# Kernel optimization log

Hardware: AMD Instinct MI355X
Metric: run time of the kernel (lower is better)

Reference implementation:

```python
"""Two layers of a hybrid bidirectional encoder trunk applied to two request groups with shared weights.

Inputs:
  x_prompt (BATCH, SEQ, D_MODEL), x_sample (DEC_BATCH, DEC_SEQ, D_MODEL)
  per-layer weights stacked on a leading DEPTH axis.
Outputs:
  (y_prompt (BATCH, SEQ, D_MODEL), y_sample (DEC_BATCH, DEC_SEQ, D_MODEL))

Each layer: x + RMSNorm_post(W_o( sum_b sigmoid(m_b) * P_b(branch_b * silu(g_b)) )), where all
branch inputs, SiLU gates and merge gates come from ONE projection of RMSNorm_pre(x):
  A: 2-D neighbourhood attention on a (ROWS x GRID_W) token grid, window min(8,ROWS) x 16, clamped
     at borders, learned per-head 2-D relative position bias.
  B: FNet mixing: real part of the 2-D DFT over (positions, group channels) per channel group.
  C: Conformer convolution module: GLU -> centred depthwise conv (width 31) -> LayerNorm -> swish,
     with its final pointwise projection being the branch projection P_C.
"""
import jax, jax.numpy as jnp
from jax import lax
import numpy as np

D_MODEL = 1024
BATCH = 32
SEQ = 2048
DEPTH = 2
DEC_BATCH = 4
DEC_SEQ = 8192

GRID_W = 64
WIN_R = 8
WIN_C = 16
NA_HEADS = 8
NA_HEAD_DIM = 64
NA_WIDTH = NA_HEADS * NA_HEAD_DIM
FT_GROUPS = 4
FT_GROUP_DIM = 64
FT_WIDTH = FT_GROUPS * FT_GROUP_DIM
CV_WIDTH = 256
CV_KERNEL = 31
NORM_EPS = 1e-6
NEG_INF = -1e30
SPLIT_SIZES = (NA_WIDTH, NA_WIDTH, NA_WIDTH, NA_WIDTH,
               FT_WIDTH, FT_WIDTH,
               CV_WIDTH, CV_WIDTH, CV_WIDTH,
               D_MODEL, D_MODEL, D_MODEL)
D_IN = sum(SPLIT_SIZES)


def rms_norm(x, g):
    x32 = x.astype(jnp.float32)
    y = x32 * lax.rsqrt(jnp.mean(x32 * x32, axis=-1, keepdims=True) + NORM_EPS)
    return (y * g.astype(jnp.float32)).astype(x.dtype)


def layer_norm(x, g, b):
    x32 = x.astype(jnp.float32)
    mu = jnp.mean(x32, axis=-1, keepdims=True)
    xc = x32 - mu
    var = jnp.mean(xc * xc, axis=-1, keepdims=True)
    y = xc * lax.rsqrt(var + NORM_EPS) * g.astype(jnp.float32) + b.astype(jnp.float32)
    return y.astype(x.dtype)


def neighbourhood_attention(q, k, v, rel_pos_bias):
    b, l = q.shape[0], q.shape[1]
    rows = l // GRID_W
    wr = min(WIN_R, rows)
    qg = q.reshape(b, rows, GRID_W, NA_HEADS, NA_HEAD_DIM) * (NA_HEAD_DIM ** -0.5)
    kg = k.reshape(b, rows, GRID_W, NA_HEADS, NA_HEAD_DIM)
    vg = v.reshape(b, rows, GRID_W, NA_HEADS, NA_HEAD_DIM)
    col = jnp.arange(GRID_W)
    c_start = jnp.clip(col - WIN_C // 2, 0, GRID_W - WIN_C)
    col_valid = (col[None, :] >= c_start[:, None]) & (col[None, :] < c_start[:, None] + WIN_C)
    dc_idx = jnp.clip(col[None, :] - col[:, None] + WIN_C - 1, 0, 2 * WIN_C - 2)
    bias_c = rel_pos_bias[:, :, dc_idx]

    def row_block(r):
        r_start = jnp.clip(r - wr // 2, 0, rows - wr)
        k_blk = lax.dynamic_slice_in_dim(kg, r_start, wr, axis=1)
        v_blk = lax.dynamic_slice_in_dim(vg, r_start, wr, axis=1)
        q_row = lax.dynamic_index_in_dim(qg, r, axis=1, keepdims=False)
        dr_idx = r_start + jnp.arange(wr) - r + WIN_R - 1
        bias = jnp.take(bias_c, dr_idx, axis=1).transpose(0, 2, 1, 3)
        s = jnp.einsum('bqhd,bikhd->bhqik', q_row, k_blk).astype(jnp.float32)
        s = s + bias[None].astype(jnp.float32)
        s = jnp.where(col_valid[None, None, :, None, :], s, NEG_INF)
        p = jax.nn.softmax(s.reshape(b, NA_HEADS, GRID_W, wr * GRID_W), axis=-1)
        p = p.reshape(b, NA_HEADS, GRID_W, wr, GRID_W).astype(v.dtype)
        return jnp.einsum('bhqik,bikhd->bqhd', p, v_blk)

    out = lax.map(row_block, jnp.arange(rows))
    return out.transpose(1, 0, 2, 3, 4).reshape(b, l, NA_WIDTH)


def fourier_mix(u):
    b, l, _ = u.shape
    ug = u.reshape(b, l, FT_GROUPS, FT_GROUP_DIM).astype(jnp.float32)
    f = jnp.fft.fft2(ug, axes=(1, 3), norm="ortho").real
    return f.reshape(b, l, FT_WIDTH).astype(u.dtype)


def conformer_conv(u_val, u_glu_gate, dw_w, dw_b, ln_g, ln_b):
    h = u_val * jax.nn.sigmoid(u_glu_gate)
    h = lax.conv_general_dilated(
        h, dw_w.astype(h.dtype)[:, None, :], window_strides=(1,),
        padding=[(CV_KERNEL // 2, CV_KERNEL // 2)],
        dimension_numbers=('NWC', 'WIO', 'NWC'), feature_group_count=CV_WIDTH) + dw_b
    return jax.nn.silu(layer_norm(h, ln_g, ln_b))


def encoder_layer(x, pre_g, post_g, w_in, rpb, dw_w, dw_b, cn_g, cn_b, w_a, w_b, w_c, w_o):
    b, l, _ = x.shape
    h = rms_norm(x, pre_g)
    z = h @ w_in
    split_pts = np.cumsum(SPLIT_SIZES)[:-1].tolist()
    (q, k, v, gate_a, u_b, gate_b, c_val, c_glu, gate_c,
     merge_a, merge_b, merge_c) = jnp.split(z, split_pts, axis=-1)
    heads = lambda t: t.reshape(b, l, NA_HEADS, NA_HEAD_DIM)
    y_a = neighbourhood_attention(heads(q), heads(k), heads(v), rpb) * jax.nn.silu(gate_a)
    y_b = fourier_mix(u_b) * jax.nn.silu(gate_b)
    y_c = conformer_conv(c_val, c_glu, dw_w, dw_b, cn_g, cn_b) * jax.nn.silu(gate_c)
    merged = (jax.nn.sigmoid(merge_a) * (y_a @ w_a)
              + jax.nn.sigmoid(merge_b) * (y_b @ w_b)
              + jax.nn.sigmoid(merge_c) * (y_c @ w_c))
    return x + rms_norm(merged @ w_o, post_g)


def setup_inputs(seed: int = 0) -> dict:
    key = jax.random.key(seed)
    ks = jax.random.split(key, 16)
    f32 = jnp.float32
    nrm = lambda k, shape, scale: (jax.random.normal(k, shape, f32) * scale).astype(f32)
    return {
        "x_prompt": nrm(ks[0], (BATCH, SEQ, D_MODEL), 1.0),
        "x_sample": nrm(ks[1], (DEC_BATCH, DEC_SEQ, D_MODEL), 1.0),
        "pre_norm_g": 1.0 + nrm(ks[2], (DEPTH, D_MODEL), 0.05),
        "post_norm_g": 1.0 + nrm(ks[3], (DEPTH, D_MODEL), 0.05),
        "w_in": nrm(ks[4], (DEPTH, D_MODEL, D_IN), D_MODEL ** -0.5),
        "rel_pos_bias": nrm(ks[5], (DEPTH, NA_HEADS, 2 * WIN_R - 1, 2 * WIN_C - 1), 0.5),
        "c_dw_w": nrm(ks[6], (DEPTH, CV_KERNEL, CV_WIDTH), CV_KERNEL ** -0.5),
        "c_dw_b": nrm(ks[7], (DEPTH, CV_WIDTH), 0.02),
        "c_norm_g": 1.0 + nrm(ks[8], (DEPTH, CV_WIDTH), 0.05),
        "c_norm_b": nrm(ks[9], (DEPTH, CV_WIDTH), 0.02),
        "w_a_out": nrm(ks[10], (DEPTH, NA_WIDTH, D_MODEL), NA_WIDTH ** -0.5),
        "w_b_out": nrm(ks[11], (DEPTH, FT_WIDTH, D_MODEL), FT_WIDTH ** -0.5),
        "w_c_out": nrm(ks[12], (DEPTH, CV_WIDTH, D_MODEL), CV_WIDTH ** -0.5),
        "w_o": nrm(ks[13], (DEPTH, D_MODEL, D_MODEL), D_MODEL ** -0.5),
    }


def reference(x_prompt, x_sample, pre_norm_g, post_norm_g, w_in, rel_pos_bias, c_dw_w, c_dw_b,
              c_norm_g, c_norm_b, w_a_out, w_b_out, w_c_out, w_o):
    y_prompt = x_prompt
    y_sample = x_sample
    for i in range(DEPTH):
        params = (pre_norm_g[i], post_norm_g[i], w_in[i], rel_pos_bias[i], c_dw_w[i], c_dw_b[i],
                  c_norm_g[i], c_norm_b[i], w_a_out[i], w_b_out[i], w_c_out[i], w_o[i])
        y_prompt = encoder_layer(y_prompt, *params)
        y_sample = encoder_layer(y_sample, *params)
    return (y_prompt, y_sample)
```

## Files before the change

### kernel.hip

```cpp
#include <hip/hip_runtime.h>
#include <hip/hip_cooperative_groups.h>
#include <cstdio>
#include <cstdint>
namespace cg = cooperative_groups;

#ifndef MK_ONE_LAUNCH
#define MK_ONE_LAUNCH 1
#endif

#ifndef PH_MASK
#define PH_MASK 0xFFFF
#endif
#define PHON(k) (((PH_MASK) >> (k)) & 1)
#define LAS __attribute__((address_space(3)))
typedef unsigned short bf16_t;
typedef short bf16x8 __attribute__((ext_vector_type(8)));
typedef short s16x4 __attribute__((ext_vector_type(4)));
typedef float f32x4 __attribute__((ext_vector_type(4)));
typedef unsigned u32x4 __attribute__((ext_vector_type(4)));
typedef unsigned u32x2 __attribute__((ext_vector_type(2)));

constexpr int DM = 1024;
constexpr int MP = 65536;
constexpr int MTOK = 98304;
constexpr int DIN = 6400;
constexpr int NG1 = 2560;
constexpr int ZMW = 1536;
constexpr int NYQ = 49152;
constexpr float EPS = 1e-6f;

constexpr size_t MiB = 1u << 20;
constexpr size_t WS_WIN = 0;
constexpr size_t WS_WG = 10 * MiB;
constexpr size_t WS_WM = 14 * MiB;
constexpr size_t WS_WA = 26 * MiB;
constexpr size_t WS_WB = 28 * MiB;
constexpr size_t WS_WC = 29 * MiB;
constexpr size_t WS_WO = 30 * MiB;
constexpr size_t WS_T = 34 * MiB;
constexpr size_t WS_RS = 35 * MiB;
constexpr size_t WS_SS = 35 * MiB + 512 * 1024;
constexpr size_t WS_XB = 36 * MiB;
constexpr size_t WS_ZM = 228 * MiB;
constexpr size_t WS_ZT = 516 * MiB;
constexpr size_t WS_YQ = 708 * MiB;
constexpr size_t WS_Y = 804 * MiB;
constexpr size_t WS_END = 996 * MiB;

constexpr int NWAVES = 8;
constexpr int LDS_BYTES = 163840;

__device__ __forceinline__ unsigned f2bf(float f) { unsigned u = __builtin_bit_cast(unsigned, f); return (u + 0x7fffu + ((u >> 16) & 1u)) >> 16; }
__device__ __forceinline__ unsigned pk2(float lo, float hi) { unsigned r; asm("v_cvt_pk_bf16_f32 %0, %1, %2" : "=v"(r) : "v"(lo), "v"(hi)); return r; }
__device__ __forceinline__ float bf2f(unsigned b) { return __builtin_bit_cast(float, b << 16); }
__device__ __forceinline__ float bflo(unsigned w) { return __builtin_bit_cast(float, w << 16); }
__device__ __forceinline__ float bfhi(unsigned w) { return __builtin_bit_cast(float, w & 0xffff0000u); }
__device__ __forceinline__ float sigmoidf_(float x) { return __builtin_amdgcn_rcpf(1.0f + __expf(-x)); }
__device__ __forceinline__ float siluf_(float x) { return x * __builtin_amdgcn_rcpf(1.0f + __expf(-x)); }
__device__ __forceinline__ float wave_sum(float v) {
#pragma unroll
    for (int o = 1; o < 64; o <<= 1) v += __shfl_xor(v, o);
    return v;
}
#define LDS_WAIT() asm volatile("s_waitcnt lgkmcnt(0)" ::: "memory")
#define GAS __attribute__((address_space(1)))

namespace pg8 {
constexpr int BM = 256, BK = 64, HALF = 128, HTB = HALF * BK * 2, STAGE_BYTES = 8 * HTB, NXCD = 8, WGM = 8;
__device__ __forceinline__ int lds_byte(int r, int c) { const int st = (r >> 4) * 2 + (c >> 5), rr = r & 15, cc = c & 31, ob = rr * 64 + cc * 2; return st * 1024 + (ob ^ (((ob >> 9) & 1) << 5)); }
__device__ __forceinline__ void stage_rc(int b, int& R, int& C) { const int st = b / 1024, sb = b % 1024, swz = sb ^ (((sb >> 9) & 1) << 5); R = (st >> 1) * 16 + swz / 64; C = (st & 1) * 32 + (swz % 64) / 2; }

__device__ __forceinline__ int perm32(int rho) { const int n = rho >> 4, i = rho & 15; return 8 * (i >> 2) + 4 * n + (i & 3); }
struct Unit { int pm, pn; };
struct Gemm { const bf16_t* A; const bf16_t* Bt; int M, N, K, lda, ldb; };

struct StaticOrder {
    int nM, nN, nwg, G, c;
    __device__ __forceinline__ void init(int M, int N, int G_, int c_) { nM = M / BM; nN = N / BM; nwg = nM * nN; G = G_; c = c_; }
    __device__ __forceinline__ bool next(int i, Unit& u) const {
// ... 151 lines not shown
        const size_t hAc = (size_t)HALF * lda * 2;
        for (int t = 0; t < nt; t += 2) {
            const bool last = (t == nt - 2);
            const char* a1 = cA + (size_t)(t + 1) * kstep;
            const char* a2 = last ? nA : cA + (size_t)(t + 2) * kstep; const char* b2 = last ? nB : cB + (size_t)(t + 2) * kstep;
            const int lda2 = last ? ldan : lda, ldb2 = last ? ldbn : ldb;
            const size_t hA2 = (size_t)HALF * lda2 * 2, hB2 = (size_t)HALF * ldb2 * 2;
            const char* a3 = a2 + kstep; const char* b3 = b2 + kstep;
            PG8_LDB(B0, 0, 0); PG8_LDB(B1, 0, 1); PG8_SCHED; PG8_LDA(At, 0, 0); PG8_STAGE(PG8_SA(1, 1), a1 + hAc, lda);
            PG8_WAIT_V(8); PG8_WAIT_L(0); PG8_BAR; PG8_MMA(0, 0, At, B0); PG8_MMA(0, 1, At, B1); PG8_BAR; PG8_SCHED;
            PG8_LDA(At, 0, 1); PG8_STAGEB(PG8_SB(0, 0), b2, ldb2); PG8_STAGEB(PG8_SB(0, 1), b2 + hB2, ldb2); PG8_STAGE(PG8_SA(0, 0), a2, lda2);
            PG8_WAIT_V(8); PG8_WAIT_L(0); PG8_BAR; PG8_MMA(1, 0, At, B0); PG8_MMA(1, 1, At, B1); PG8_BAR; PG8_SCHED;
            PG8_LDB(B0, 1, 0); PG8_LDB(B1, 1, 1); PG8_SCHED; PG8_LDA(At, 1, 0); PG8_STAGE(PG8_SA(0, 1), a2 + hA2, lda2);
            PG8_WAIT_V(8); PG8_WAIT_L(0); PG8_BAR; PG8_MMA(0, 0, At, B0); PG8_MMA(0, 1, At, B1); PG8_BAR; PG8_SCHED;
            PG8_LDA(At, 1, 1); PG8_STAGEB(PG8_SB(1, 0), b3, ldb2); PG8_STAGEB(PG8_SB(1, 1), b3 + hB2, ldb2); PG8_STAGE(PG8_SA(1, 0), a3, lda2);
            PG8_WAIT_V(8); PG8_WAIT_L(0); PG8_BAR; PG8_MMA(1, 0, At, B0); PG8_MMA(1, 1, At, B1); PG8_BAR; PG8_SCHED;
        }
        if (wr == 0) PG8_BAR;
        E(acc, cur, wr, wc, fr, fq);
        if (!has_next) break;
#pragma unroll
        for (int a = 0; a < 2; ++a)
#pragma unroll
            for (int b = 0; b < 2; ++b)
#pragma unroll
                for (int m = 0; m < 4; ++m)
#pragma unroll
                    for (int n = 0; n < 2; ++n) acc[a][b][m][n] = (f32x4){0.f, 0.f, 0.f, 0.f};
        cur = nxt; cA = nA; cB = nB; lda = ldan; ldb = ldbn; nt = ntn; ++ui;
        if (wr == 1) PG8_BAR;
    }
    PG8_WAIT_V(0);
    PG8_BAR;
#undef PG8_SA
#undef PG8_SB
#undef PG8_STAGE
#undef PG8_STAGEB
#undef PG8_STAGE_X
#undef PG8_LDA
#undef PG8_LDB
#undef PG8_MMA
#undef PG8_WAIT_V
#undef PG8_WAIT_L
#undef PG8_BAR
#undef PG8_SCHED
}

#define EPI_ROWS_BEGIN  _Pragma("unroll") for (int ai = 0; ai < 2; ++ai) _Pragma("unroll") for (int m = 0; m < 4; ++m) { const int row = u.pm * BM + ai * HALF + wr * 64 + m * 16 + fr;
#define EPI_COLS_BEGIN  _Pragma("unroll") for (int bj = 0; bj < 2; ++bj) _Pragma("unroll") for (int n = 0; n < 2; ++n) { const int col = bj * HALF + wc * 32 + 8 * fq + 4 * n; f32x4 v = acc[ai][bj][m][n];
#define EPI_END } }
#define EPI_COLS8_BEGIN  _Pragma("unroll") for (int bj = 0; bj < 2; ++bj) { const int col = bj * HALF + wc * 32 + 8 * fq; const f32x4 v0 = acc[ai][bj][m][0], v1 = acc[ai][bj][m][1];

struct EpiG1 {
    const float* rs; bf16_t* ZM; bf16_t* ZT;
    __device__ __forceinline__ void operator()(const f32x4 (&acc)[2][2][4][2], const Unit& u, int wr, int wc, int fr, int fq) const {
        const int pn = u.pn;
        if (pn >= 4 && pn < 6) {
            const int d0 = (pn - 4) * 256;
            EPI_ROWS_BEGIN
            EPI_COLS_BEGIN
                GAS bf16_t* d = (GAS bf16_t*)ZT + ((size_t)(row >> 6) * 512 + d0 + col) * 64 + (row & 63);
                const unsigned w0 = pk2(v[0], v[1]), w1 = pk2(v[2], v[3]);
                d[0] = (bf16_t)w0; d[64] = (bf16_t)(w0 >> 16); d[128] = (bf16_t)w1; d[192] = (bf16_t)(w1 >> 16);
            EPI_END
        } else if (pn >= 6 && pn < 8) {
            const int j0 = (pn - 6) * 256;
            EPI_ROWS_BEGIN
            EPI_COLS_BEGIN
                GAS bf16_t* d = (GAS bf16_t*)ZT + (size_t)MTOK * 512 + ((size_t)(row >> 9) * 512 + j0 + col) * 512 + (row & 511);
                const unsigned w0 = pk2(v[0], v[1]), w1 = pk2(v[2], v[3]);
                d[0] = (bf16_t)w0; d[512] = (bf16_t)(w0 >> 16); d[1024] = (bf16_t)w1; d[1536] = (bf16_t)(w1 >> 16);
            EPI_END
        } else {
            const int cm = (pn < 4 ? pn : pn - 4) * 256;
            EPI_ROWS_BEGIN
            EPI_COLS8_BEGIN
                u32x4 w; w.x = pk2(v0[0], v0[1]); w.y = pk2(v0[2], v0[3]); w.z = pk2(v1[0], v1[1]); w.w = pk2(v1[2], v1[3]);
                *(GAS u32x4*)((GAS bf16_t*)ZM + (size_t)row * ZMW + cm + col) = w;
            EPI_END
        }
    }
};
struct EpiDFT {
    bf16_t* Y;
    __device__ __forceinline__ void operator()(const f32x4 (&acc)[2][2][4][2], const Unit& u, int wr, int wc, int fr, int fq) const {
        int tok0, R, q;
        if (u.pm < 128) { tok0 = (u.pm >> 2) * 2048; R = 4; q = u.pm & 3; } else { const int t = u.pm - 128; tok0 = MP + (t >> 4) * 8192; R = 16; q = t & 15; }
        EPI_ROWS_BEGIN const int p = row - u.pm * BM;
        EPI_COLS_BEGIN
            const int k0 = u.pn * BM + col;
            GAS bf16_t* d = (GAS bf16_t*)Y + (size_t)(tok0 + R * k0 + q) * DM + 512 + p;
            const unsigned w0 = pk2(v[0], v[1]), w1 = pk2(v[2], v[3]);
            d[0] = (bf16_t)w0; d[(size_t)R * DM] = (bf16_t)(w0 >> 16); d[(size_t)2 * R * DM] = (bf16_t)w1; d[(size_t)3 * R * DM] = (bf16_t)(w1 >> 16);
        EPI_END
    }
};
struct EpiG2 {
    const float* rs; bf16_t* Y;
    __device__ __forceinline__ void operator()(const f32x4 (&acc)[2][2][4][2], const Unit& u, int wr, int wc, int fr, int fq) const {
        EPI_ROWS_BEGIN
        EPI_COLS8_BEGIN
            GAS u32x4* p = (GAS u32x4*)((GAS bf16_t*)Y + (size_t)row * DM + u.pn * BM + col);
            const u32x4 y = *p; u32x4 w;
            w.x = pk2(bflo(y.x) * siluf_(v0[0]), bfhi(y.x) * siluf_(v0[1])); w.y = pk2(bflo(y.y) * siluf_(v0[2]), bfhi(y.y) * siluf_(v0[3]));
            w.z = pk2(bflo(y.z) * siluf_(v1[0]), bfhi(y.z) * siluf_(v1[1])); w.w = pk2(bflo(y.w) * siluf_(v1[2]), bfhi(y.w) * siluf_(v1[3]));
            *p = w;
        EPI_END
    }
};
struct ProgG34 {
    StaticOrder S; const bf16_t* Y; const bf16_t* XB; const char* wsb; const bf16_t* WM; int layer;
    __device__ __forceinline__ bool next(int i, UnitX& u) const { Unit t; if (!S.next(i / 6, t)) return false; u.pm = t.pm; u.pn = t.pn; u.seg = i % 6; return true; }
    __device__ __forceinline__ void desc(const UnitX& u, const char*& A, const char*& B, int& lda, int& ldb, int& nt) const {
        const int b = u.seg >> 1; lda = DM;
        if (u.seg & 1) { A = (const char*)(XB + (size_t)u.pm * BM * DM); B = (const char*)(WM + (size_t)b * DM * DM + (size_t)u.pn * BM * DM); ldb = DM; nt = DM / BK; }
        else { const int kb = (b == 0) ? 512 : 256, ac = (b == 0) ? 0 : (b == 1 ? 512 : 768);
            const size_t woff = (size_t)((b == 0) ? 26 : 27 + b) * MiB + (size_t)layer * ((b == 0) ? MiB : MiB / 2);
            const bf16_t* w = (const bf16_t*)(wsb + woff);
            A = (const char*)(Y + (size_t)u.pm * BM * DM + ac); B = (const char*)(w + (size_t)u.pn * BM * kb); ldb = kb; nt = kb / BK; }
    }
};
struct EpiG34 {
    const float* rs; bf16_t* PT; bf16_t* MT; bf16_t* MG;
    __device__ __forceinline__ void operator()(const f32x4 (&acc)[2][2][4][2], const UnitX& u, int wr, int wc, int fr_, int fq_) const {
        int fr = fr_, fq = fq_; asm volatile("" : "+v"(fr), "+v"(fq));
        if ((u.seg & 1) == 0) {
            EPI_ROWS_BEGIN
            EPI_COLS8_BEGIN
                u32x4 w; w.x = pk2(v0[0], v0[1]); w.y = pk2(v0[2], v0[3]); w.z = pk2(v1[0], v1[1]); w.w = pk2(v1[2], v1[3]);
                *(GAS u32x4*)(PT + (size_t)(row - u.pm * BM) * 256 + col) = w;
            EPI_END
        } else {
            const int mode = u.seg >> 1;
            GAS bf16_t* dst = (mode == 2) ? (GAS bf16_t*)MG + (size_t)u.pm * BM * DM + u.pn * BM : (GAS bf16_t*)MT;
            const int dld = (mode == 2) ? DM : 256;
            const int rl0 = wr * 64 + fr, c0 = wc * 32 + 8 * fq;
#pragma unroll
            for (int ai = 0; ai < 2; ++ai) {
                u32x4 pv[4][2], mv[4][2];
#pragma unroll
                for (int m = 0; m < 4; ++m)
#pragma unroll
                    for (int bj = 0; bj < 2; ++bj) pv[m][bj] = *(const GAS u32x4*)(PT + (size_t)(ai * HALF + rl0 + m * 16) * 256 + bj * HALF + c0);
                if (mode != 0) {
#pragma unroll
                    for (int m = 0; m < 4; ++m)
#pragma unroll
// ... 24 lines not shown
    bf16_t* O; float* ss;
    __device__ __forceinline__ void operator()(const f32x4 (&acc)[2][2][4][2], const Unit& u, int wr, int wc, int fr, int fq) const {
        EPI_ROWS_BEGIN float q = 0.f;
        EPI_COLS8_BEGIN
            u32x4 w; w.x = pk2(v0[0], v0[1]); w.y = pk2(v0[2], v0[3]); w.z = pk2(v1[0], v1[1]); w.w = pk2(v1[2], v1[3]);
            *(GAS u32x4*)((GAS bf16_t*)O + (size_t)row * DM + u.pn * BM + col) = w;
            q += ((v0[0] * v0[0] + v0[1] * v0[1]) + (v0[2] * v0[2] + v0[3] * v0[3])) + ((v1[0] * v1[0] + v1[1] * v1[1]) + (v1[2] * v1[2] + v1[3] * v1[3]));
        }
            q += __shfl_xor(q, 16); q += __shfl_xor(q, 32);
            if (fq == 0) atomicAdd(ss + row, q);
        }
    }
};
}

__device__ __forceinline__ void transpose_item(const float* W, int K, int pitch, int c0, int ncols, bf16_t* WT, int row_off, const float* g, float scale, LAS float* scr, int item, int lane) {
    const int nblk = ncols / 32, kb = item / nblk, nb = item % nblk, k0 = 64 * kb, n0 = 32 * nb;
#pragma unroll 8
    for (int i = 0; i < 32; ++i) { const int kk = 2 * i + (lane >> 5); float w = W[(size_t)(k0 + kk) * pitch + c0 + n0 + (lane & 31)] * scale; if (g) w *= g[k0 + kk]; scr[kk * 33 + (lane & 31)] = w; }
    LDS_WAIT(); asm volatile("" ::: "memory");
    const int c = lane & 7;
#pragma unroll
    for (int j = 0; j < 4; ++j) { const int n = (lane >> 3) + 8 * j; const LAS float* s = scr + (8 * c) * 33 + n;
        u32x4 o; o.x = pk2(s[0 * 33], s[1 * 33]); o.y = pk2(s[2 * 33], s[3 * 33]); o.z = pk2(s[4 * 33], s[5 * 33]); o.w = pk2(s[6 * 33], s[7 * 33]);
        *(u32x4*)(WT + (size_t)(row_off + n0 + n) * K + k0 + 8 * c) = o; }
    LDS_WAIT(); asm volatile("" ::: "memory");
}

struct Args { const float* in[14]; float* out; unsigned char* ws; int ph_lo, ph_hi; };

__device__ __forceinline__ void grid_row_info(int gr, int& seqbase, int& r, int& nrows) {
    if (gr < 1024) { seqbase = (gr >> 5) << 11; r = gr & 31; nrows = 32; } else { const int g2 = gr - 1024; seqbase = MP + ((g2 >> 7) << 13); r = g2 & 127; nrows = 128; }
}

constexpr int AT_NSLOT = 9, AT_KSLOT = 9216, AT_VSLOT = 8704, AT_VOFF = AT_NSLOT * AT_KSLOT, AT_BOFF = AT_VOFF + AT_NSLOT * AT_VSLOT;
static_assert(AT_BOFF + 465 * 4 <= LDS_BYTES, "attention LDS map");
__device__ __forceinline__ void attn_fill_issue(const GAS bf16_t* ZM, const GAS bf16_t* ZT, int tok0, int head, int tid, u32x4& kreg, u32x4& vreg) {
    kreg = *(const GAS u32x4*)(ZM + (size_t)(tok0 + (tid >> 3)) * ZMW + 512 + head * 64 + (tid & 7) * 8);
    vreg = *(const GAS u32x4*)(ZT + ((size_t)(tok0 >> 6) * 512 + head * 64) * 64 + tid * 8);
}
__device__ __forceinline__ void attn_fill_write(LAS unsigned char* lds, int slot, int tid, const u32x4 kreg, const u32x4 vreg) {
    *(LAS u32x4*)(lds + slot * AT_KSLOT + (tid >> 3) * 144 + (tid & 7) * 16) = kreg;
    LAS u32x2* vp = (LAS u32x2*)(lds + AT_VOFF + slot * AT_VSLOT + (tid >> 3) * 136 + (tid & 7) * 16);
    u32x2 a; a.x = vreg.x; a.y = vreg.y; u32x2 b; b.x = vreg.z; b.y = vreg.w;
    vp[0] = a; vp[1] = b;
}
__device__ __forceinline__ void attn_row_lds(LAS unsigned char* lds, int seqbase, int r, int rs, int head, int lane, int wave, const bf16x8 bq0, const bf16x8 bq1, GAS bf16_t* Y, const unsigned (&bcp)[32]) {
    const int g = wave & 3;
    const int qi = lane & 15, h4 = lane >> 4;
    const int cs = (g == 0) ? 0 : (g == 1) ? 8 : (g == 2) ? 24 : 32;
    const int qc = 16 * g + qi;
    const int qtok = seqbase + r * 64 + qc;
    const int sb = rs % AT_NSLOT;
    f32x4 S[16];
    float mx = -3.0e38f;
#pragma unroll
    for (int hb = 0; hb < 2; ++hb) {
        bf16x8 ak[8][2];
#pragma unroll
        for (int tt = 0; tt < 8; ++tt) {
            const int t = hb * 8 + tt, kr = t >> 1, hf = t & 1;
            int slot = sb + kr; slot = slot >= AT_NSLOT ? slot - AT_NSLOT : slot;
            const LAS unsigned char* kp = lds + slot * AT_KSLOT + (cs + 16 * hf + qi) * 144 + h4 * 16;
            ak[tt][0] = *(const LAS bf16x8*)kp; ak[tt][1] = *(const LAS bf16x8*)(kp + 64);
        }
        __builtin_amdgcn_sched_barrier(0);
#pragma unroll
        for (int tt = 0; tt < 8; ++tt) {
            const int t = hb * 8 + tt;
            f32x4 s = {0.f, 0.f, 0.f, 0.f};
            s = __builtin_amdgcn_mfma_f32_16x16x32_bf16(ak[tt][0], bq0, s, 0, 0, 0);
            s = __builtin_amdgcn_mfma_f32_16x16x32_bf16(ak[tt][1], bq1, s, 0, 0, 0);
            s[0] += bflo(bcp[2 * t]); s[1] += bfhi(bcp[2 * t]); s[2] += bflo(bcp[2 * t + 1]); s[3] += bfhi(bcp[2 * t + 1]);
            mx = fmaxf(mx, fmaxf(fmaxf(s[0], s[1]), fmaxf(s[2], s[3])));
            S[t] = s;
        }
        __builtin_amdgcn_sched_barrier(0);
    }
    mx = fmaxf(mx, __shfl_xor(mx, 16)); mx = fmaxf(mx, __shfl_xor(mx, 32));
    float sum = 0.f;
    bf16x8 pf[8];
#pragma unroll
    for (int kr = 0; kr < 8; ++kr) {
        const f32x4 a = S[kr * 2], b = S[kr * 2 + 1];
        const float p0 = __expf(a[0] - mx), p1 = __expf(a[1] - mx), p2 = __expf(a[2] - mx), p3 = __expf(a[3] - mx);
        const float p4 = __expf(b[0] - mx), p5 = __expf(b[1] - mx), p6 = __expf(b[2] - mx), p7 = __expf(b[3] - mx);
        sum += ((p0 + p1) + (p2 + p3)) + ((p4 + p5) + (p6 + p7));
        u32x4 w; w.x = pk2(p0, p1); w.y = pk2(p2, p3); w.z = pk2(p4, p5); w.w = pk2(p6, p7);
        pf[kr] = __builtin_bit_cast(bf16x8, w);
    }
    sum += __shfl_xor(sum, 16); sum += __shfl_xor(sum, 32);
    const float inv = __builtin_amdgcn_rcpf(sum);
    GAS bf16_t* yp = Y + (size_t)qtok * DM + head * 64 + 4 * h4;
#pragma unroll
    for (int dp = 0; dp < 2; ++dp) {
        u32x2 vf[2][8][2];
#pragma unroll
        for (int dti = 0; dti < 2; ++dti)
#pragma unroll
            for (int kr = 0; kr < 8; ++kr) {
                int slot = sb + kr; slot = slot >= AT_NSLOT ? slot - AT_NSLOT : slot;
                const LAS unsigned char* vp = lds + AT_VOFF + slot * AT_VSLOT + ((2 * dp + dti) * 16 + qi) * 136 + (cs + 4 * h4) * 2;
                vf[dti][kr][0] = *(const LAS u32x2*)vp; vf[dti][kr][1] = *(const LAS u32x2*)(vp + 32);
            }
        __builtin_amdgcn_sched_barrier(0);
#pragma unroll
        for (int dti = 0; dti < 2; ++dti) {
            f32x4 o = {0.f, 0.f, 0.f, 0.f};
#pragma unroll
            for (int kr = 0; kr < 8; ++kr) {
                u32x4 w; w.x = vf[dti][kr][0].x; w.y = vf[dti][kr][0].y; w.z = vf[dti][kr][1].x; w.w = vf[dti][kr][1].y;
                o = __builtin_amdgcn_mfma_f32_16x16x32_bf16(__builtin_bit_cast(bf16x8, w), pf[kr], o, 0, 0, 0);
            }
            u32x2 w; w.x = pk2(o[0] * inv, o[1] * inv); w.y = pk2(o[2] * inv, o[3] * inv);
            *(GAS u32x2*)(yp + (2 * dp + dti) * 16) = w;
        }
        __builtin_amdgcn_sched_barrier(0);
    }
}
#define ATT_RS(r_) ((r_) - 4 < 0 ? 0 : ((r_) - 4 > nrows - 8 ? nrows - 8 : (r_) - 4))
__device__ __forceinline__ void attn_unit(LAS unsigned char* lds, int seqbase, int nrows, int ra, int rb, int head, int tid, int lane, int wave,
                                          const bf16_t* ZM_, const bf16_t* ZT_, bf16_t* Y_, const float* rpb) {
    const GAS bf16_t* ZM = (const GAS bf16_t*)ZM_; const GAS bf16_t* ZT = (const GAS bf16_t*)ZT_; GAS bf16_t* Y = (GAS bf16_t*)Y_;
    const int rsel = wave >> 2;
    const int lo = ATT_RS(ra);
    int top = lo + 8;
    {   u32x4 kreg[9], vreg[9];
#pragma unroll
        for (int k = 0; k < 9; ++k) { int row = lo + k; row = row > nrows - 1 ? nrows - 1 : row; attn_fill_issue(ZM, ZT, seqbase + row * 64, head, tid, kreg[k], vreg[k]); }
        LAS float* bw = (LAS float*)(lds + AT_BOFF);
        if (tid < 465) bw[tid] = rpb[head * 465 + tid];
#pragma unroll
        for (int k = 0; k < 9; ++k) attn_fill_write(lds, (lo + k) % AT_NSLOT, tid, kreg[k], vreg[k]);
    }
    const GAS bf16_t* qbase = ZM + (size_t)(seqbase + 16 * (wave & 3) + (lane & 15)) * ZMW + head * 64 + 8 * (lane >> 4);
    bf16x8 q0 = *(const GAS bf16x8*)(qbase + (size_t)(ra + rsel) * 64 * ZMW), q1 = *(const GAS bf16x8*)(qbase + (size_t)(ra + rsel) * 64 * ZMW + 32);
    __syncthreads();
    unsigned bcp[32]; int cdelta = 1000;
#pragma unroll
    for (int i = 0; i < 32; ++i) bcp[i] = 0u;
#pragma unroll 1
    for (int r = ra; r < rb; r += 2) {
        const int rr = r + rsel, rs = ATT_RS(rr);
        if (rs - rr != cdelta) {
            cdelta = rs - rr;
            const LAS float* bias = (const LAS float*)(lds + AT_BOFF);
            const int g_ = wave & 3, qi_ = lane & 15, h4_ = lane >> 4, cs_ = (g_ == 0) ? 0 : (g_ == 1) ? 8 : (g_ == 2) ? 24 : 32, qc_ = 16 * g_ + qi_;
            int cst_ = qc_ - 8; cst_ = cst_ < 0 ? 0 : cst_; cst_ = cst_ > 48 ? 48 : cst_;
#pragma unroll
            for (int t = 0; t < 16; ++t) {
                float bv[4];
#pragma unroll
                for (int e = 0; e < 4; ++e) {
                    const int kc = cs_ + 16 * (t & 1) + 4 * h4_ + e; int dc = kc - qc_ + 15; dc = dc < 0 ? 0 : dc; dc = dc > 30 ? 30 : dc;
                    const float b = bias[(cdelta + (t >> 1) + 7) * 31 + dc];
                    bv[e] = ((kc >= cst_) && (kc < cst_ + 16)) ? b : -1.0e30f;
                }
                bcp[2 * t] = pk2(bv[0], bv[1]); bcp[2 * t + 1] = pk2(bv[2], bv[3]);
            }
        }
        const int rqn = (r + 2 < rb) ? rr + 2 : rr;
        const bf16x8 nq0 = *(const GAS bf16x8*)(qbase + (size_t)rqn * 64 * ZMW), nq1 = *(const GAS bf16x8*)(qbase + (size_t)rqn * 64 * ZMW + 32);
        int ntop = (r + 2 < rb) ? ATT_RS(r + 3) + 7 : top; ntop = ntop < top ? top : ntop;
        const int nnew = ntop - top;
        u32x4 kreg0 = {0u, 0u, 0u, 0u}, vreg0 = {0u, 0u, 0u, 0u}, kreg1 = {0u, 0u, 0u, 0u}, vreg1 = {0u, 0u, 0u, 0u};
        if (nnew >= 1) attn_fill_issue(ZM, ZT, seqbase + (top + 1) * 64, head, tid, kreg0, vreg0);
        if (nnew >= 2) attn_fill_issue(ZM, ZT, seqbase + (top + 2) * 64, head, tid, kreg1, vreg1);
// ... 64 lines not shown
            const float irs = RS[m];
#pragma unroll
            for (int j = 0; j < 4; ++j) { v[j][0] = bflo(xv[j].x) * irs; v[j][1] = bfhi(xv[j].x) * irs; v[j][2] = bflo(xv[j].y) * irs; v[j][3] = bfhi(xv[j].y) * irs; }
        } else {
            const GAS f32x4* xr = (const GAS f32x4*)((m < MP) ? x_prompt + (size_t)m * DM : x_sample + (size_t)(m - MP) * DM) + lane;
#pragma unroll
            for (int j = 0; j < 4; ++j) v[j] = xr[64 * j];
        }
        if constexpr (MODE != 0) {
            const float rq = rsqrtf(SS[m] * (1.0f / DM) + EPS);
            const GAS u32x2* orow = (const GAS u32x2*)((const GAS bf16_t*)O + (size_t)m * DM) + lane;
#pragma unroll
            for (int j = 0; j < 4; ++j) { const u32x2 ov = orow[64 * j]; const f32x4 gp = *((const GAS f32x4*)gpost + lane + 64 * j);
                v[j][0] += bflo(ov.x) * rq * gp[0]; v[j][1] += bfhi(ov.x) * rq * gp[1]; v[j][2] += bflo(ov.y) * rq * gp[2]; v[j][3] += bfhi(ov.y) * rq * gp[3]; }
            if constexpr (MODE == 2) {
                GAS f32x4* orow2 = (GAS f32x4*)(out + (size_t)m * DM) + lane;
#pragma unroll
                for (int j = 0; j < 4; ++j) orow2[64 * j] = v[j];
            }
        }
        if constexpr (MODE != 2) {
            float s = 0.f;
#pragma unroll
            for (int j = 0; j < 4; ++j) s += (v[j][0] * v[j][0] + v[j][1] * v[j][1]) + (v[j][2] * v[j][2] + v[j][3] * v[j][3]);
            s = wave_sum(s);
            const float ms = s * (1.0f / DM) + EPS;
            const float rsv = rsqrtf(ms);
#pragma unroll
            for (int j = 0; j < 4; ++j) { u32x2 w; w.x = pk2(v[j][0] * rsv, v[j][1] * rsv); w.y = pk2(v[j][2] * rsv, v[j][3] * rsv); xbrow[64 * j] = w; }
            if (lane == 0) { RS[m] = sqrtf(ms); SS[m] = 0.f; }
        }
    }
}

__global__ void __launch_bounds__(NWAVES * 64, 2) fwd_kernel(Args args) {
    extern __shared__ __attribute__((aligned(16))) unsigned char lds_raw[];
    LAS unsigned char* lds = (LAS unsigned char*)lds_raw;
    const int G = gridDim.x, bx = blockIdx.x;
    for (int ph = args.ph_lo; ph < args.ph_hi; ++ph) {
        if (ph > args.ph_lo) { cg::this_grid().sync(); }
        int tid = threadIdx.x; asm volatile("" : "+v"(tid));
        const int lane = tid & 63, wave = __builtin_amdgcn_readfirstlane(tid >> 6);
        const int gw = bx * NWAVES + wave, NGW = G * NWAVES;
        unsigned char* ws = args.ws; asm volatile("" : "+s"(ws));
        const float* x_prompt = args.in[0]; const float* x_sample = args.in[1];
        float* out = args.out;
        bf16_t* XB = (bf16_t*)(ws + WS_XB); bf16_t* OB = XB;
        bf16_t* ZM = (bf16_t*)(ws + WS_ZM); bf16_t* PB = ZM;
        bf16_t* ZT = (bf16_t*)(ws + WS_ZT); bf16_t* MG = ZT;
        bf16_t* YQ = (bf16_t*)(ws + WS_YQ);
        bf16_t* Y = (bf16_t*)(ws + WS_Y);
        bf16_t* TT = (bf16_t*)(ws + WS_T);
        float* RS = (float*)(ws + WS_RS); float* SS = (float*)(ws + WS_SS);
        const int layer = (ph == 0) ? 0 : (ph - 1) / 7;
        const int sub = (ph == 0) ? -1 : (ph - 1) % 7;
        const bf16_t* WIN = (const bf16_t*)(ws + WS_WIN) + (size_t)layer * NG1 * DM;
        const bf16_t* WG = (const bf16_t*)(ws + WS_WG) + (size_t)layer * DM * DM;
        const bf16_t* WM = (const bf16_t*)(ws + WS_WM) + (size_t)layer * 3072 * DM;
        const bf16_t* WA = (const bf16_t*)(ws + WS_WA) + (size_t)layer * DM * 512;
        const bf16_t* WB = (const bf16_t*)(ws + WS_WB) + (size_t)layer * DM * 256;
        const bf16_t* WC = (const bf16_t*)(ws + WS_WC) + (size_t)layer * DM * 256;
        const bf16_t* WO = (const bf16_t*)(ws + WS_WO) + (size_t)layer * DM * DM;

        if (PHON(0) && ph == 0) {
            LAS float* scr = (LAS float*)(lds + wave * 16384);
            for (int l = 0; l < 2; ++l) {
                const float* w_in = args.in[4] + (size_t)l * DM * DIN;
                const float* gpre = args.in[2] + l * DM;
                bf16_t* win = (bf16_t*)(ws + WS_WIN) + (size_t)l * NG1 * DM;
                bf16_t* wg = (bf16_t*)(ws + WS_WG) + (size_t)l * DM * DM;
                bf16_t* wm = (bf16_t*)(ws + WS_WM) + (size_t)l * 3072 * DM;
                for (int job = 0; job < 7; ++job) {
                    int c0, nc, ro; bf16_t* dst; float sc = 1.f;
                    switch (job) {
                        case 0: c0 = 0; nc = 512; dst = win; ro = 0; sc = 0.125f; break;
                        case 1: c0 = 512; nc = 1024; dst = win; ro = 512; break;
                        case 2: c0 = 2560; nc = 512; dst = win; ro = 2048; break;
                        case 3: c0 = 1536; nc = 512; dst = wg; ro = 0; break;
                        case 4: c0 = 2304; nc = 256; dst = wg; ro = 512; break;
                        case 5: c0 = 3072; nc = 256; dst = wg; ro = 768; break;
                        default: c0 = 3328; nc = 3072; dst = wm; ro = 0; break;
                    }
                    const int nitems = (DM / 64) * (nc / 32);
                    for (int it = gw; it < nitems; it += NGW) transpose_item(w_in, DM, DIN, c0, nc, dst, ro, gpre, sc, scr, it, lane);
                }
                {   const int ni = (512 / 64) * (DM / 32);
                    for (int it = gw; it < ni; it += NGW) transpose_item(args.in[10] + (size_t)l * 512 * DM, 512, DM, 0, DM, (bf16_t*)(ws + WS_WA) + (size_t)l * DM * 512, 0, nullptr, 1.f, scr, it, lane); }
                {   const int ni = (256 / 64) * (DM / 32);
                    for (int it = gw; it < ni; it += NGW) transpose_item(args.in[11] + (size_t)l * 256 * DM, 256, DM, 0, DM, (bf16_t*)(ws + WS_WB) + (size_t)l * DM * 256, 0, nullptr, 1.f, scr, it, lane);
                    for (int it = gw; it < ni; it += NGW) transpose_item(args.in[12] + (size_t)l * 256 * DM, 256, DM, 0, DM, (bf16_t*)(ws + WS_WC) + (size_t)l * DM * 256, 0, nullptr, 1.f, scr, it, lane); }
                {   const int ni = (DM / 64) * (DM / 32);
                    for (int it = gw; it < ni; it += NGW) transpose_item(args.in[13] + (size_t)l * DM * DM, DM, DM, 0, DM, (bf16_t*)(ws + WS_WO) + (size_t)l * DM * DM, 0, nullptr, 1.f, scr, it, lane); }
                LAS float* ctab = (LAS float*)(lds + 131072);
                if (l == 0) { if (tid < 64) { float sn, cs; sincospif((float)tid * (1.0f / 32.0f), &sn, &cs); ctab[tid] = cs; ctab[64 + tid] = sn; } __syncthreads(); }
                for (int idx = bx * 512 + tid; idx < DM * 256; idx += G * 512) {
                    const int k = idx >> 8, p = idx & 255, grp = p >> 6, mm = p & 63;
                    const f32x4* wrow = (const f32x4*)(w_in + (size_t)k * DIN + 2048 + grp * 64);
                    float are = 0.f, aim = 0.f;
#pragma unroll 4
                    for (int c4 = 0; c4 < 16; ++c4) { const f32x4 w = wrow[c4];
#pragma unroll
                        for (int e = 0; e < 4; ++e) { const int t = (mm * (4 * c4 + e)) & 63; are += w[e] * ctab[t]; aim -= w[e] * ctab[64 + t]; } }
                    const float gk = gpre[k];
                    win[(size_t)(1536 + p) * DM + k] = (bf16_t)f2bf(are * gk);
                    win[(size_t)(1536 + 256 + p) * DM + k] = (bf16_t)f2bf(aim * gk);
                }
            }
            for (int idx = bx * 512 + tid; idx < 512 * 512; idx += G * 512) {
                const int kp = idx >> 9, lp = idx & 511; float sn, cs; sincospif((float)((kp * lp) & 511) * (1.0f / 256.0f), &sn, &cs);
                TT[(size_t)kp * 1024 + lp] = (bf16_t)f2bf(cs); TT[(size_t)kp * 1024 + 512 + lp] = (bf16_t)f2bf(sn);
            }
        }
        if (PHON(1) && (ph == 0 || sub == 6)) {
            const float* gpost = args.in[3] + layer * DM;
            if (ph == 0) row_pass<0>(gw, NGW, lane, x_prompt, x_sample, out, XB, Y, RS, SS, gpost);
            else if (layer == 0) row_pass<1>(gw, NGW, lane, x_prompt, x_sample, out, XB, Y, RS, SS, gpost);
            else row_pass<2>(gw, NGW, lane, x_prompt, x_sample, out, XB, Y, RS, SS, gpost);
        } else if (PHON(2) && sub == 0) {
            pg8::Gemm g{XB, WIN, MTOK, NG1, DM, DM, DM}; pg8::StaticOrder S; S.init(MTOK, NG1, G, bx);
            pg8::EpiG1 E{RS, ZM, ZT};
            pg8::gemm_phase<pg8::EpiG1, pg8::StaticOrder, true>(lds, g, S, E);
        } else if (sub == 1) {
            if (PHON(3)) {
                const float* rpb = args.in[5] + (size_t)layer * 8 * 15 * 31;
                for (int un = bx; un < 512; un += G) {
                    if (un < 256) attn_unit(lds, (un >> 3) * 2048, 32, 0, 32, un & 7, tid, lane, wave, ZM, ZT, Y, rpb);
                    else { const int v = un - 256, st = v & 7; attn_unit(lds, MP + (v >> 6) * 8192, 128, st * 16, st * 16 + 16, (v >> 3) & 7, tid, lane, wave, ZM, ZT, Y, rpb); }
                }
            }
            if (PHON(4)) {
                constexpr int CT = 64, HR = CT + 30, NIT = (HR * 32 + 511) / 512, TPH = CT / 2, NHV = TPH + 30, LNT = CT / 8;
                static_assert((HR + CT) * 1024 <= LDS_BYTES, "conv LDS map");
                LAS float* hbuf = (LAS float*)lds; LAS float* cbuf = (LAS float*)(lds + HR * 1024);
                const float* dww = args.in[6] + (size_t)layer * 31 * 256; const float* dwb = args.in[7] + layer * 256;
                const float* lng = args.in[8] + layer * 256; const float* lnb = args.in[9] + layer * 256;
                const int c = tid & 255, half = tid >> 8;
                float w[31];
#pragma unroll
                for (int j = 0; j < 31; ++j) w[j] = dww[j * 256 + c];
                const float bc = dwb[c];
                const f32x4 lg = *((const f32x4*)lng + lane), lb = *((const f32x4*)lnb + lane);
                u32x4 pa[NIT], pb[NIT];
#define CONV_ISSUE(cu_) do { const int t0g_ = (cu_) * CT; \
                    int sbeg_, send_; if (t0g_ < MP) { sbeg_ = t0g_ & ~2047; send_ = sbeg_ + 2048; } else { sbeg_ = MP + ((t0g_ - MP) & ~8191); send_ = sbeg_ + 8192; } \
                    _Pragma("unroll") for (int k = 0; k < NIT; ++k) { \
                        const int it = tid + k * 512, i = it >> 5, c8 = (it & 31) * 8; const int tok = t0g_ - 15 + i; \
                        int tokc = tok < sbeg_ ? sbeg_ : tok; tokc = tokc > send_ - 1 ? send_ - 1 : tokc;     \
                        const u32x4 la_ = *(const GAS u32x4*)((const GAS bf16_t*)ZM + (size_t)tokc * ZMW + 1024 + c8), lb_ = *(const GAS u32x4*)((const GAS bf16_t*)ZM + (size_t)tokc * ZMW + 1280 + c8); \
                        const unsigned keep_ = (tok >= sbeg_ && tok < send_) ? 0xffffffffu : 0u; \
                        pa[k].x = la_.x & keep_; pa[k].y = la_.y & keep_; pa[k].z = la_.z & keep_; pa[k].w = la_.w & keep_; pb[k] = lb_; \
                    } } while (0)
                for (int cu = bx; cu < MTOK / CT; cu += G) {
                    const int t0g = cu * CT;
                    CONV_ISSUE(cu);
#pragma unroll
                    for (int k = 0; k < NIT; ++k) {
                        const int it = tid + k * 512, i = it >> 5, c8 = (it & 31) * 8;
                        if (it < HR * 32) {
                            const u32x4 a = pa[k], b = pb[k]; f32x4 h0, h1;
                            h0[0] = bflo(a.x) * sigmoidf_(bflo(b.x)); h0[1] = bfhi(a.x) * sigmoidf_(bfhi(b.x)); h0[2] = bflo(a.y) * sigmoidf_(bflo(b.y)); h0[3] = bfhi(a.y) * sigmoidf_(bfhi(b.y));
                            h1[0] = bflo(a.z) * sigmoidf_(bflo(b.z)); h1[1] = bfhi(a.z) * sigmoidf_(bfhi(b.z)); h1[2] = bflo(a.w) * sigmoidf_(bflo(b.w)); h1[3] = bfhi(a.w) * sigmoidf_(bfhi(b.w));
                            *(LAS f32x4*)(hbuf + i * 256 + c8) = h0; *(LAS f32x4*)(hbuf + i * 256 + c8 + 4) = h1;
                        }
                    }
                    __syncthreads();
                    {   float hv[NHV];
#pragma unroll
                        for (int i = 0; i < NHV; ++i) hv[i] = hbuf[(half * TPH + i) * 256 + c];
#pragma unroll
                        for (int tt = 0; tt < TPH; ++tt) {
                            float a = bc;
#pragma unroll
                            for (int j = 0; j < 31; ++j) a += w[j] * hv[tt + j];
                            cbuf[(half * TPH + tt) * 256 + c] = a;
                        }
                    }
                    __syncthreads();
#pragma unroll 4
                    for (int tt = 0; tt < LNT; ++tt) {
                        const int t = wave * LNT + tt;
                        const f32x4 xv = *(const LAS f32x4*)(cbuf + t * 256 + 4 * lane);
                        const float mean = wave_sum((xv[0] + xv[1]) + (xv[2] + xv[3])) * (1.0f / 256.0f);
                        const f32x4 d = xv - mean;
                        const float var = wave_sum((d[0] * d[0] + d[1] * d[1]) + (d[2] * d[2] + d[3] * d[3])) * (1.0f / 256.0f);
                        const float rstd = rsqrtf(var + EPS);
                        const float y0 = siluf_(d[0] * rstd * lg[0] + lb[0]), y1 = siluf_(d[1] * rstd * lg[1] + lb[1]), y2 = siluf_(d[2] * rstd * lg[2] + lb[2]), y3 = siluf_(d[3] * rstd * lg[3] + lb[3]);
                        u32x2 wv; wv.x = pk2(y0, y1); wv.y = pk2(y2, y3);
                        *(GAS u32x2*)((GAS bf16_t*)Y + (size_t)(t0g + t) * DM + 768 + 4 * lane) = wv;
                    }
                }
            }
            if (PHON(5)) {
                float t4r[2][4], t4i[2][4], t16r[2][16], t16i[2][16];
                const int bt = tid & 255, bh = tid >> 8;
                {   const float s4 = rsqrtf(64.0f * 2048.0f), s16 = rsqrtf(64.0f * 8192.0f);
#pragma unroll
                    for (int h = 0; h < 2; ++h) {
#pragma unroll
                        for (int q = 0; q < 4; ++q) { float sn, cs; sincospif(-2.0f * (float)(q * (2 * bt + h)) / 2048.0f, &sn, &cs); t4r[h][q] = cs * s4; t4i[h][q] = sn * s4; }
#pragma unroll
                        for (int q = 0; q < 16; ++q) { float sn, cs; sincospif(-2.0f * (float)(q * (2 * bt + h)) / 8192.0f, &sn, &cs); t16r[h][q] = cs * s16; t16i[h][q] = sn * s16; } } }
                for (int un = bx; un < 32 * 32; un += G) { const int seq = un >> 5, p = (un & 31) * 8 + bh * 4; butterfly_unit<4, 4>(seq * 2048, seq * 1024 + p, p, bt, ZT, YQ, t4r, t4i); }
                for (int un = bx; un < 4 * 128; un += G) { const int seq = un >> 7, p = (un & 127) * 2 + bh; butterfly_unit<16, 1>(MP + seq * 8192, 32768 + seq * 4096 + p, p, bt, ZT, YQ, t16r, t16i); }
            }
        } else if (PHON(6) && sub == 2) {
            pg8::Gemm g{YQ, TT, NYQ, 512, 1024, 1024, 1024}; pg8::StaticOrder S; S.init(NYQ, 512, G, bx);
            pg8::EpiDFT E{Y};
            pg8::gemm_phase<pg8::EpiDFT, pg8::StaticOrder, true>(lds, g, S, E);
        } else if (PHON(7) && sub == 3) {
            pg8::Gemm g{XB, WG, MTOK, DM, DM, DM, DM}; pg8::StaticOrder S; S.init(MTOK, DM, G, bx);
            pg8::EpiG2 E{RS, Y};
            pg8::gemm_phase<pg8::EpiG2, pg8::StaticOrder, true>(lds, g, S, E);
        } else if (sub == 4) {
            pg8::ProgG34 PG; PG.S.init(MTOK, DM, G, bx); PG.Y = Y; PG.XB = XB; PG.wsb = (const char*)ws; PG.WM = WM; PG.layer = layer;
            pg8::EpiG34 EG{RS, PB + (size_t)bx * 65536, PB + (size_t)(256 + bx) * 65536, MG};
            pg8::gemm_multi<pg8::EpiG34, pg8::ProgG34>(lds, PG, EG);
        } else if (PHON(10) && sub == 5) {
            pg8::Gemm g{MG, WO, MTOK, DM, DM, DM, DM}; pg8::StaticOrder S; S.init(MTOK, DM, G, bx);
            pg8::EpiG5 E{Y, SS};
            pg8::gemm_phase<pg8::EpiG5, pg8::StaticOrder, true>(lds, g, S, E);
        }
    }
}

extern "C" void kernel_launch(void* const* d_in, const int* in_sizes, int n_in, void* d_out, int out_size, void* d_ws, size_t ws_size, hipStream_t stream) {
    static int grid = 0;
    if (grid == 0) {
        if (n_in != 14 || ws_size < WS_END) { fprintf(stderr, "kernel_launch: bad inputs (n_in %d, ws %zu < %zu)\n", n_in, ws_size, (size_t)WS_END); grid = -1; return; }
        int dev = 0, cus = 0, per_cu = 0;
        hipGetDevice(&dev); hipDeviceGetAttribute(&cus, hipDeviceAttributeMultiprocessorCount, dev);
        if (hipFuncSetAttribute((const void*)fwd_kernel, hipFuncAttributeMaxDynamicSharedMemorySize, LDS_BYTES) != hipSuccess) { fprintf(stderr, "hipFuncSetAttribute failed\n"); grid = -1; return; }
        hipOccupancyMaxActiveBlocksPerMultiprocessor(&per_cu, (const void*)fwd_kernel, NWAVES * 64, LDS_BYTES);
        (void)hipGetLastError();
        if (per_cu < 1) { fprintf(stderr, "occupancy query says 0 blocks per CU\n"); }
        grid = cus;
    }
    if (grid < 0) return;
    Args a{};
    for (int i = 0; i < 14; ++i) a.in[i] = (const float*)d_in[i];
    a.out = (float*)d_out; a.ws = (unsigned char*)d_ws;
#if MK_ONE_LAUNCH
    a.ph_lo = 0; a.ph_hi = 15;
    void* kargs[] = {&a};
    hipError_t e = hipLaunchCooperativeKernel((const void*)fwd_kernel, dim3(grid), dim3(NWAVES * 64), kargs, LDS_BYTES, stream);
    if (e != hipSuccess) fprintf(stderr, "cooperative launch failed: %s (grid %d)\n", hipGetErrorString(e), grid);
#else
    for (int ph = 0; ph < 15; ++ph) {
        a.ph_lo = ph; a.ph_hi = ph + 1;
        hipLaunchKernelGGL(fwd_kernel, dim3(grid), dim3(NWAVES * 64), LDS_BYTES, stream, a);
    }
#endif
}
```

Measured before the change: 5.587 ms.

## Fold gate GEMM into input projection and apply SiLU gates in branch epilogues

The separate gate GEMM phase (XB x WG) is removed. Its weight columns are appended to the first projection (NG1 grows from 2560 to 3584), whose epilogue writes silu(gate) into Y. The attention, DFT and conv branch epilogues now read that gate from Y and multiply it in before writing, and the per-layer phase count drops from 7 to 6. This cuts one grid-wide phase and barrier per layer and removes a read-modify-write pass over Y, at the cost of extra gate loads in each branch epilogue and a wider first GEMM.

```diff
diff --git a/kernel.hip b/kernel.hip
--- a/kernel.hip
+++ b/kernel.hip
@@ -24,7 +24,7 @@
 constexpr int MP = 65536;
 constexpr int MTOK = 98304;
 constexpr int DIN = 6400;
-constexpr int NG1 = 2560;
+constexpr int NG1 = 3584;
 constexpr int ZMW = 1536;
 constexpr int NYQ = 49152;
 constexpr float EPS = 1e-6f;
@@ -282,9 +282,18 @@
 #define EPI_COLS8_BEGIN  _Pragma("unroll") for (int bj = 0; bj < 2; ++bj) { const int col = bj * HALF + wc * 32 + 8 * fq; const f32x4 v0 = acc[ai][bj][m][0], v1 = acc[ai][bj][m][1];
 
 struct EpiG1 {
-    const float* rs; bf16_t* ZM; bf16_t* ZT;
+    const float* rs; bf16_t* ZM; bf16_t* ZT; bf16_t* Y;
     __device__ __forceinline__ void operator()(const f32x4 (&acc)[2][2][4][2], const Unit& u, int wr, int wc, int fr, int fq) const {
         const int pn = u.pn;
+        if (pn >= 10) {
+            const int cm = (pn - 10) * 256;
+            EPI_ROWS_BEGIN
+            EPI_COLS8_BEGIN
+                u32x4 w; w.x = pk2(siluf_(v0[0]), siluf_(v0[1])); w.y = pk2(siluf_(v0[2]), siluf_(v0[3])); w.z = pk2(siluf_(v1[0]), siluf_(v1[1])); w.w = pk2(siluf_(v1[2]), siluf_(v1[3]));
+                *(GAS u32x4*)((GAS bf16_t*)Y + (size_t)row * DM + cm + col) = w;
+            EPI_END
+            return;
+        }
         if (pn >= 4 && pn < 6) {
             const int d0 = (pn - 4) * 256;
             EPI_ROWS_BEGIN
@@ -316,13 +325,31 @@
     __device__ __forceinline__ void operator()(const f32x4 (&acc)[2][2][4][2], const Unit& u, int wr, int wc, int fr, int fq) const {
         int tok0, R, q;
         if (u.pm < 128) { tok0 = (u.pm >> 2) * 2048; R = 4; q = u.pm & 3; } else { const int t = u.pm - 128; tok0 = MP + (t >> 4) * 8192; R = 16; q = t & 15; }
-        EPI_ROWS_BEGIN const int p = row - u.pm * BM;
-        EPI_COLS_BEGIN
-            const int k0 = u.pn * BM + col;
-            GAS bf16_t* d = (GAS bf16_t*)Y + (size_t)(tok0 + R * k0 + q) * DM + 512 + p;
-            const unsigned w0 = pk2(v[0], v[1]), w1 = pk2(v[2], v[3]);
-            d[0] = (bf16_t)w0; d[(size_t)R * DM] = (bf16_t)(w0 >> 16); d[(size_t)2 * R * DM] = (bf16_t)w1; d[(size_t)3 * R * DM] = (bf16_t)(w1 >> 16);
-        EPI_END
+#pragma unroll
+        for (int ai = 0; ai < 2; ++ai)
+#pragma unroll
+            for (int m = 0; m < 4; ++m) {
+                const int p = ai * HALF + wr * 64 + m * 16 + fr;
+                GAS bf16_t* db = (GAS bf16_t*)Y + (size_t)(tok0 + q) * DM + 512 + p;
+                bf16_t gv[2][2][4];
+#pragma unroll
+                for (int bj = 0; bj < 2; ++bj)
+#pragma unroll
+                    for (int n = 0; n < 2; ++n)
+#pragma unroll
+                        for (int e = 0; e < 4; ++e) gv[bj][n][e] = db[(size_t)R * (u.pn * BM + bj * HALF + wc * 32 + 8 * fq + 4 * n + e) * DM];
+                __builtin_amdgcn_sched_barrier(0);
+#pragma unroll
+                for (int bj = 0; bj < 2; ++bj)
+#pragma unroll
+                    for (int n = 0; n < 2; ++n) {
+                        const f32x4 v = acc[ai][bj][m][n];
+                        const unsigned w0 = pk2(v[0] * bf2f(gv[bj][n][0]), v[1] * bf2f(gv[bj][n][1])), w1 = pk2(v[2] * bf2f(gv[bj][n][2]), v[3] * bf2f(gv[bj][n][3]));
+                        GAS bf16_t* d = db + (size_t)R * (u.pn * BM + bj * HALF + wc * 32 + 8 * fq + 4 * n) * DM;
+                        d[0] = (bf16_t)w0; d[(size_t)R * DM] = (bf16_t)(w0 >> 16); d[(size_t)2 * R * DM] = (bf16_t)w1; d[(size_t)3 * R * DM] = (bf16_t)(w1 >> 16);
+                    }
+                __builtin_amdgcn_sched_barrier(0);
+            }
     }
 };
 struct EpiG2 {
@@ -453,6 +480,10 @@
     const int qc = 16 * g + qi;
     const int qtok = seqbase + r * 64 + qc;
     const int sb = rs % AT_NSLOT;
+    GAS bf16_t* yp = Y + (size_t)qtok * DM + head * 64 + 4 * h4;
+    u32x2 gt[4];
+#pragma unroll
+    for (int dt = 0; dt < 4; ++dt) gt[dt] = *(const GAS u32x2*)(yp + dt * 16);
     f32x4 S[16];
     float mx = -3.0e38f;
 #pragma unroll
@@ -492,7 +523,6 @@
     }
     sum += __shfl_xor(sum, 16); sum += __shfl_xor(sum, 32);
     const float inv = __builtin_amdgcn_rcpf(sum);
-    GAS bf16_t* yp = Y + (size_t)qtok * DM + head * 64 + 4 * h4;
 #pragma unroll
     for (int dp = 0; dp < 2; ++dp) {
         u32x2 vf[2][8][2];
@@ -513,7 +543,8 @@
                 u32x4 w; w.x = vf[dti][kr][0].x; w.y = vf[dti][kr][0].y; w.z = vf[dti][kr][1].x; w.w = vf[dti][kr][1].y;
                 o = __builtin_amdgcn_mfma_f32_16x16x32_bf16(__builtin_bit_cast(bf16x8, w), pf[kr], o, 0, 0, 0);
             }
-            u32x2 w; w.x = pk2(o[0] * inv, o[1] * inv); w.y = pk2(o[2] * inv, o[3] * inv);
+            const u32x2 gq = gt[2 * dp + dti];
+            u32x2 w; w.x = pk2(o[0] * inv * bflo(gq.x), o[1] * inv * bfhi(gq.x)); w.y = pk2(o[2] * inv * bflo(gq.y), o[3] * inv * bfhi(gq.y));
             *(GAS u32x2*)(yp + (2 * dp + dti) * 16) = w;
         }
         __builtin_amdgcn_sched_barrier(0);
@@ -684,10 +715,9 @@
         bf16_t* Y = (bf16_t*)(ws + WS_Y);
         bf16_t* TT = (bf16_t*)(ws + WS_T);
         float* RS = (float*)(ws + WS_RS); float* SS = (float*)(ws + WS_SS);
-        const int layer = (ph == 0) ? 0 : (ph - 1) / 7;
-        const int sub = (ph == 0) ? -1 : (ph - 1) % 7;
+        const int layer = (ph == 0) ? 0 : (ph - 1) / 6;
+        const int sub = (ph == 0) ? -1 : (ph - 1) % 6;
         const bf16_t* WIN = (const bf16_t*)(ws + WS_WIN) + (size_t)layer * NG1 * DM;
-        const bf16_t* WG = (const bf16_t*)(ws + WS_WG) + (size_t)layer * DM * DM;
         const bf16_t* WM = (const bf16_t*)(ws + WS_WM) + (size_t)layer * 3072 * DM;
         const bf16_t* WA = (const bf16_t*)(ws + WS_WA) + (size_t)layer * DM * 512;
         const bf16_t* WB = (const bf16_t*)(ws + WS_WB) + (size_t)layer * DM * 256;
@@ -700,7 +730,6 @@
                 const float* w_in = args.in[4] + (size_t)l * DM * DIN;
                 const float* gpre = args.in[2] + l * DM;
                 bf16_t* win = (bf16_t*)(ws + WS_WIN) + (size_t)l * NG1 * DM;
-                bf16_t* wg = (bf16_t*)(ws + WS_WG) + (size_t)l * DM * DM;
                 bf16_t* wm = (bf16_t*)(ws + WS_WM) + (size_t)l * 3072 * DM;
                 for (int job = 0; job < 7; ++job) {
                     int c0, nc, ro; bf16_t* dst; float sc = 1.f;
@@ -708,9 +737,9 @@
                         case 0: c0 = 0; nc = 512; dst = win; ro = 0; sc = 0.125f; break;
                         case 1: c0 = 512; nc = 1024; dst = win; ro = 512; break;
                         case 2: c0 = 2560; nc = 512; dst = win; ro = 2048; break;
-                        case 3: c0 = 1536; nc = 512; dst = wg; ro = 0; break;
-                        case 4: c0 = 2304; nc = 256; dst = wg; ro = 512; break;
-                        case 5: c0 = 3072; nc = 256; dst = wg; ro = 768; break;
+                        case 3: c0 = 1536; nc = 512; dst = win; ro = 2560; break;
+                        case 4: c0 = 2304; nc = 256; dst = win; ro = 3072; break;
+                        case 5: c0 = 3072; nc = 256; dst = win; ro = 3328; break;
                         default: c0 = 3328; nc = 3072; dst = wm; ro = 0; break;
                     }
                     const int nitems = (DM / 64) * (nc / 32);
@@ -743,14 +772,14 @@
                 TT[(size_t)kp * 1024 + lp] = (bf16_t)f2bf(cs); TT[(size_t)kp * 1024 + 512 + lp] = (bf16_t)f2bf(sn);
             }
         }
-        if (PHON(1) && (ph == 0 || sub == 6)) {
+        if (PHON(1) && (ph == 0 || sub == 5)) {
             const float* gpost = args.in[3] + layer * DM;
             if (ph == 0) row_pass<0>(gw, NGW, lane, x_prompt, x_sample, out, XB, Y, RS, SS, gpost);
             else if (layer == 0) row_pass<1>(gw, NGW, lane, x_prompt, x_sample, out, XB, Y, RS, SS, gpost);
             else row_pass<2>(gw, NGW, lane, x_prompt, x_sample, out, XB, Y, RS, SS, gpost);
         } else if (PHON(2) && sub == 0) {
             pg8::Gemm g{XB, WIN, MTOK, NG1, DM, DM, DM}; pg8::StaticOrder S; S.init(MTOK, NG1, G, bx);
-            pg8::EpiG1 E{RS, ZM, ZT};
+            pg8::EpiG1 E{RS, ZM, ZT, Y};
             pg8::gemm_phase<pg8::EpiG1, pg8::StaticOrder, true>(lds, g, S, E);
         } else if (sub == 1) {
             if (PHON(3)) {
@@ -817,8 +846,10 @@
                         const float var = wave_sum((d[0] * d[0] + d[1] * d[1]) + (d[2] * d[2] + d[3] * d[3])) * (1.0f / 256.0f);
                         const float rstd = rsqrtf(var + EPS);
                         const float y0 = siluf_(d[0] * rstd * lg[0] + lb[0]), y1 = siluf_(d[1] * rstd * lg[1] + lb[1]), y2 = siluf_(d[2] * rstd * lg[2] + lb[2]), y3 = siluf_(d[3] * rstd * lg[3] + lb[3]);
-                        u32x2 wv; wv.x = pk2(y0, y1); wv.y = pk2(y2, y3);
-                        *(GAS u32x2*)((GAS bf16_t*)Y + (size_t)(t0g + t) * DM + 768 + 4 * lane) = wv;
+                        GAS u32x2* yo = (GAS u32x2*)((GAS bf16_t*)Y + (size_t)(t0g + t) * DM + 768 + 4 * lane);
+                        const u32x2 gq = *yo;
+                        u32x2 wv; wv.x = pk2(y0 * bflo(gq.x), y1 * bfhi(gq.x)); wv.y = pk2(y2 * bflo(gq.y), y3 * bfhi(gq.y));
+                        *yo = wv;
                     }
                 }
             }
@@ -839,15 +870,11 @@
             pg8::Gemm g{YQ, TT, NYQ, 512, 1024, 1024, 1024}; pg8::StaticOrder S; S.init(NYQ, 512, G, bx);
             pg8::EpiDFT E{Y};
             pg8::gemm_phase<pg8::EpiDFT, pg8::StaticOrder, true>(lds, g, S, E);
-        } else if (PHON(7) && sub == 3) {
-            pg8::Gemm g{XB, WG, MTOK, DM, DM, DM, DM}; pg8::StaticOrder S; S.init(MTOK, DM, G, bx);
-            pg8::EpiG2 E{RS, Y};
-            pg8::gemm_phase<pg8::EpiG2, pg8::StaticOrder, true>(lds, g, S, E);
-        } else if (sub == 4) {
+        } else if (sub == 3) {
             pg8::ProgG34 PG; PG.S.init(MTOK, DM, G, bx); PG.Y = Y; PG.XB = XB; PG.wsb = (const char*)ws; PG.WM = WM; PG.layer = layer;
             pg8::EpiG34 EG{RS, PB + (size_t)bx * 65536, PB + (size_t)(256 + bx) * 65536, MG};
             pg8::gemm_multi<pg8::EpiG34, pg8::ProgG34>(lds, PG, EG);
-        } else if (PHON(10) && sub == 5) {
+        } else if (PHON(10) && sub == 4) {
             pg8::Gemm g{MG, WO, MTOK, DM, DM, DM, DM}; pg8::StaticOrder S; S.init(MTOK, DM, G, bx);
             pg8::EpiG5 E{Y, SS};
             pg8::gemm_phase<pg8::EpiG5, pg8::StaticOrder, true>(lds, g, S, E);
@@ -872,12 +899,12 @@
     for (int i = 0; i < 14; ++i) a.in[i] = (const float*)d_in[i];
     a.out = (float*)d_out; a.ws = (unsigned char*)d_ws;
 #if MK_ONE_LAUNCH
-    a.ph_lo = 0; a.ph_hi = 15;
+    a.ph_lo = 0; a.ph_hi = 13;
     void* kargs[] = {&a};
     hipError_t e = hipLaunchCooperativeKernel((const void*)fwd_kernel, dim3(grid), dim3(NWAVES * 64), kargs, LDS_BYTES, stream);
     if (e != hipSuccess) fprintf(stderr, "cooperative launch failed: %s (grid %d)\n", hipGetErrorString(e), grid);
 #else
-    for (int ph = 0; ph < 15; ++ph) {
+    for (int ph = 0; ph < 13; ++ph) {
         a.ph_lo = ph; a.ph_hi = ph + 1;
         hipLaunchKernelGGL(fwd_kernel, dim3(grid), dim3(NWAVES * 64), LDS_BYTES, stream, a);
     }
```

Result: no change. 5.487 ms (-1.8%).
